# Kernel tuning notes

Hardware: AMD Instinct MI355X
Metric: run time of the kernel (lower is better)

## Reference

```python
"""One inference step of a 4-layer hybrid decoder trunk (post-norm DeepNorm, parallel gated branches).

Each layer:
  z = x @ w_in   (one combined projection; its columns are split among the attention q/k/v heads,
                  the HGRN2 q/f/i/output-gate heads and the two per-channel branch gates)
  A = sliding-window (128) GQA with learned per-head sinks, NoPE, banded 128-blocks   -> (.., 512)
  H = HGRN2 gated linear recurrence with state expansion (4 heads, 128x128 state)     -> (.., 512)
  m = (sigmoid(g_a) * (A @ w_up_attn) + sigmoid(g_h) * (H @ w_up_hgrn)) @ w_out
  x = LayerNorm(alpha * x + m);  x = LayerNorm(alpha * x + relu(x @ w_ff1)^2 @ w_ff2)

Inputs:
  x_prompt   (BATCH, SEQ, D_MODEL)            positions 0..SEQ-1
  x_sample   (DEC_BATCH, DEC_SEQ, D_MODEL)    positions PAST_LEN..PAST_LEN+DEC_SEQ-1
  cache_k, cache_v (DEPTH, DEC_BATCH, min(WINDOW, PAST_LEN), KV_HEADS, HEAD_DIM)  last window rows
  state_hgrn (DEPTH, DEC_BATCH, HG_HEADS, HG_DK, HG_DV)                          recurrent state
  weights stacked over DEPTH (see setup_inputs)
Outputs (tuple):
  y_prompt          (BATCH, SEQ, D_MODEL)
  y_sample          (DEC_BATCH, DEC_SEQ, D_MODEL)
  prompt_k_win      (DEPTH, BATCH, WINDOW, KV_HEADS, HEAD_DIM)      last WINDOW key rows of the prompt
  prompt_v_win      (DEPTH, BATCH, WINDOW, KV_HEADS, HEAD_DIM)
  prompt_hgrn_state (DEPTH, BATCH, HG_HEADS, HG_DK, HG_DV)
  sample_k_win      (DEPTH, DEC_BATCH, min(WINDOW, PAST_LEN), KV_HEADS, HEAD_DIM)  updated window buffer
  sample_v_win      (DEPTH, DEC_BATCH, min(WINDOW, PAST_LEN), KV_HEADS, HEAD_DIM)
  sample_hgrn_state (DEPTH, DEC_BATCH, HG_HEADS, HG_DK, HG_DV)
"""
import jax, jax.numpy as jnp
from jax import lax
import numpy as np

D_MODEL = 1024
BATCH = 4
SEQ = 4096
DEPTH = 4
DEC_BATCH = 128
DEC_SEQ = 4
PAST_LEN = 8192

WINDOW = 128
N_HEADS = 8
KV_HEADS = 2
HEAD_DIM = 64
Q_PER_KV = N_HEADS // KV_HEADS
ATT_WIDTH = N_HEADS * HEAD_DIM
HG_HEADS = 4
HG_DK = 128
HG_DV = 128
HG_KEY_WIDTH = HG_HEADS * HG_DK
HG_VAL_WIDTH = HG_HEADS * HG_DV
HG_CHUNK = 64
D_FF = 4 * D_MODEL
N_BRANCH = 2
SPLIT_SIZES = (ATT_WIDTH, KV_HEADS * HEAD_DIM, KV_HEADS * HEAD_DIM,
               HG_KEY_WIDTH, HG_KEY_WIDTH, HG_VAL_WIDTH, HG_VAL_WIDTH, N_BRANCH * D_MODEL)
IN_COLS = sum(SPLIT_SIZES)
DEEPNORM_ALPHA = (2 * DEPTH) ** 0.25
DEEPNORM_BETA = (8 * DEPTH) ** -0.25
LN_EPS = 1e-5
RMS_EPS = 1e-6
NEG_BIG = -1e30
LB_FLOOR = 1e-30


def _layer_norm(x, g, b):
    xf = x.astype(jnp.float32)
    mu = xf.mean(-1, keepdims=True)
    var = jnp.square(xf - mu).mean(-1, keepdims=True)
    y = (xf - mu) * lax.rsqrt(var + LN_EPS) * g.astype(jnp.float32) + b.astype(jnp.float32)
    return y.astype(x.dtype)


def _rms_norm(x, g):
    xf = x.astype(jnp.float32)
    return xf * lax.rsqrt(jnp.mean(jnp.square(xf), -1, keepdims=True) + RMS_EPS) * g.astype(jnp.float32)


def _sink_attention(q, k, v, mask, sink):
    s = jnp.einsum('...qkgd,...jkd->...kgqj', q.astype(jnp.float32), k.astype(jnp.float32)) * (HEAD_DIM ** -0.5)
    s = jnp.where(mask, s, NEG_BIG)
    snk = jnp.broadcast_to(sink.astype(jnp.float32).reshape(KV_HEADS, Q_PER_KV, 1, 1), s.shape[:-1] + (1,))
    p = jax.nn.softmax(jnp.concatenate([s, snk], axis=-1), axis=-1)[..., :-1]
    return jnp.einsum('...kgqj,...jkd->...qkgd', p, v.astype(jnp.float32))


def _window_attn_prompt(q, k, v, sink):
    B, S = q.shape[:2]
    nb = S // WINDOW
    qb = q.reshape(B, nb, WINDOW, KV_HEADS, Q_PER_KV, HEAD_DIM)

    def with_prev(t):
        t = t.reshape(B, nb, WINDOW, KV_HEADS, HEAD_DIM)
        prev = jnp.pad(t, ((0, 0), (1, 0), (0, 0), (0, 0), (0, 0)))[:, :-1]
        return jnp.concatenate([prev, t], axis=2)

    blk = jnp.arange(nb)[:, None, None]
    qi = jnp.arange(WINDOW)[None, :, None]
    kj = jnp.arange(2 * WINDOW)[None, None, :]
    diff = WINDOW + qi - kj
    kpos = (blk - 1) * WINDOW + kj
    mask = (diff >= 0) & (diff <= WINDOW) & (kpos >= 0)
    o = _sink_attention(qb, with_prev(k), with_prev(v), mask[None, :, None, None], sink)
    return o.reshape(B, S, ATT_WIDTH)


def _window_attn_sample(q, k_new, v_new, k_cache, v_cache, sink):
    B, T = q.shape[:2]
    W = k_cache.shape[1]
    kk = jnp.concatenate([k_cache.astype(k_new.dtype), k_new], axis=1)
    vv = jnp.concatenate([v_cache.astype(v_new.dtype), v_new], axis=1)
    qi = jnp.arange(T)[:, None]
    kj = jnp.arange(W + T)[None, :]
    diff = W + qi - kj
    mask = (diff >= 0) & (diff <= WINDOW)
    o = _sink_attention(q, kk, vv, mask, sink)
    return o.reshape(B, T, ATT_WIDTH), kk[:, T:], vv[:, T:]


def _hgrn_chunk(s0, q, k, v, logf):
    s0 = s0.astype(jnp.float32)
    C = q.shape[2]
    b = jnp.cumsum(logf, axis=2)
    o = jnp.einsum('bhtd,bhde->bhte', q * jnp.exp(b), s0)
    causal = jnp.tril(jnp.ones((C, C), dtype=bool))[None, None, :, :, None]
    diff = b[:, :, :, None, :] - b[:, :, None, :, :]
    decay = jnp.exp(jnp.where(causal, diff, NEG_BIG))
    att = jnp.einsum('bhtd,bhtsd,bhsd->bhts', q, decay, k)
    o = o + jnp.einsum('bhts,bhse->bhte', att, v)
    b_end = b[:, :, -1:, :]
    s_new = jnp.exp(b_end[:, :, 0, :])[..., None] * s0 + jnp.einsum('bhsd,bhse->bhde', k * jnp.exp(b_end - b), v)
    return s_new, o


def _hgrn_prompt(q, k, v, logf):
    B, S = q.shape[:2]
    nc = S // HG_CHUNK

    def to_chunks(t):
        return t.reshape(B, nc, HG_CHUNK, HG_HEADS, t.shape[-1]).transpose(1, 0, 3, 2, 4)

    s0 = jnp.zeros((B, HG_HEADS, HG_DK, HG_DV), jnp.float32)
    s_fin, o = lax.scan(lambda s, xs: _hgrn_chunk(s, *xs), s0,
                        (to_chunks(q), to_chunks(k), to_chunks(v), to_chunks(logf)))
    o = o.transpose(1, 0, 3, 2, 4).reshape(B, S, HG_HEADS, HG_DV)
    return o, s_fin


def _hgrn_sample(q, k, v, logf, state):
    tr = lambda t: t.transpose(0, 2, 1, 3)
    s_new, o = _hgrn_chunk(state, tr(q), tr(k), tr(v), tr(logf))
    return tr(o), s_new


def _layer(x, cache_k, cache_v, state, lb, w_in, b_gate, attn_sink, hg_norm_w,
           w_up_attn, w_up_hgrn, w_out, ln1_g, ln1_b, w_ff1, w_ff2, ln2_g, ln2_b):
    Bn, T, _ = x.shape
    z = x @ w_in
    offsets = [int(o) for o in np.cumsum(SPLIT_SIZES)[:-1]]
    aq, ak, av, hq, hf, hi, hg, gates = jnp.split(z, offsets, axis=-1)
    aq = aq.reshape(Bn, T, KV_HEADS, Q_PER_KV, HEAD_DIM)
    ak = ak.reshape(Bn, T, KV_HEADS, HEAD_DIM)
    av = av.reshape(Bn, T, KV_HEADS, HEAD_DIM)
    hf32 = hf.astype(jnp.float32)
    logf = jnp.logaddexp(jnp.log(jnp.maximum(lb, LB_FLOOR)), jnp.log1p(-lb) + jax.nn.log_sigmoid(hf32))
    hk = (1.0 - lb) * jax.nn.sigmoid(-hf32)
    hq32 = jax.nn.silu(hq.astype(jnp.float32))
    heads = lambda t, d: t.reshape(Bn, T, HG_HEADS, d)
    hq32, hk, logf = heads(hq32, HG_DK), heads(hk, HG_DK), heads(logf, HG_DK)
    hv = heads(hi.astype(jnp.float32), HG_DV)
    if cache_k is None:
        a_out = _window_attn_prompt(aq, ak, av, attn_sink)
        W = min(WINDOW, T)
        new_k, new_v = ak[:, T - W:], av[:, T - W:]
        h_o, new_s = _hgrn_prompt(hq32, hk, hv, logf)
    else:
        a_out, new_k, new_v = _window_attn_sample(aq, ak, av, cache_k, cache_v, attn_sink)
        h_o, new_s = _hgrn_sample(hq32, hk, hv, logf, state)
    h_out = (_rms_norm(h_o, hg_norm_w).reshape(Bn, T, HG_VAL_WIDTH)
             * jax.nn.silu(hg.astype(jnp.float32)))
    g = jax.nn.sigmoid(gates.astype(jnp.float32) + b_gate.astype(jnp.float32))
    g_a, g_h = g[..., :D_MODEL], g[..., D_MODEL:]
    merged = (g_a * (a_out.astype(x.dtype) @ w_up_attn).astype(jnp.float32)
              + g_h * (h_out.astype(x.dtype) @ w_up_hgrn).astype(jnp.float32))
    m = merged.astype(x.dtype) @ w_out
    x = _layer_norm(DEEPNORM_ALPHA * x + m, ln1_g, ln1_b)
    ff = jnp.square(jax.nn.relu(x @ w_ff1)) @ w_ff2
    x = _layer_norm(DEEPNORM_ALPHA * x + ff, ln2_g, ln2_b)
    return x, new_k, new_v, new_s


def setup_inputs(seed: int = 0) -> dict:
    key = jax.random.key(seed)
    ks = jax.random.split(key, 24)
    n = lambda k, shape, s=1.0: jax.random.normal(k, shape, jnp.float32) * s
    cw = min(WINDOW, PAST_LEN)
    return {
        "x_prompt": n(ks[0], (BATCH, SEQ, D_MODEL)),
        "x_sample": n(ks[1], (DEC_BATCH, DEC_SEQ, D_MODEL)),
        "cache_k": n(ks[2], (DEPTH, DEC_BATCH, cw, KV_HEADS, HEAD_DIM)),
        "cache_v": n(ks[3], (DEPTH, DEC_BATCH, cw, KV_HEADS, HEAD_DIM)),
        "state_hgrn": n(ks[4], (DEPTH, DEC_BATCH, HG_HEADS, HG_DK, HG_DV), 0.5),
        "w_in": n(ks[5], (DEPTH, D_MODEL, IN_COLS), D_MODEL ** -0.5),
        "b_gate": n(ks[6], (DEPTH, N_BRANCH * D_MODEL), 0.1),
        "attn_sink": n(ks[7], (DEPTH, N_HEADS), 0.5),
        "hgrn_lb_logits": n(ks[8], (DEPTH, HG_KEY_WIDTH), 0.5),
        "hgrn_norm_w": 1.0 + n(ks[9], (DEPTH, HG_DV), 0.1),
        "w_up_attn": n(ks[10], (DEPTH, ATT_WIDTH, D_MODEL), ATT_WIDTH ** -0.5),
        "w_up_hgrn": n(ks[11], (DEPTH, HG_VAL_WIDTH, D_MODEL), HG_VAL_WIDTH ** -0.5),
        "w_out": n(ks[12], (DEPTH, D_MODEL, D_MODEL), D_MODEL ** -0.5 * DEEPNORM_BETA),
        "ln1_g": 1.0 + n(ks[13], (DEPTH, D_MODEL), 0.1),
        "ln1_b": n(ks[14], (DEPTH, D_MODEL), 0.1),
        "w_ff1": n(ks[15], (DEPTH, D_MODEL, D_FF), D_MODEL ** -0.5),
        "w_ff2": n(ks[16], (DEPTH, D_FF, D_MODEL), D_FF ** -0.5 * DEEPNORM_BETA),
        "ln2_g": 1.0 + n(ks[17], (DEPTH, D_MODEL), 0.1),
        "ln2_b": n(ks[18], (DEPTH, D_MODEL), 0.1),
    }


def reference(x_prompt, x_sample, cache_k, cache_v, state_hgrn, w_in, b_gate, attn_sink,
              hgrn_lb_logits, hgrn_norm_w, w_up_attn, w_up_hgrn, w_out, ln1_g, ln1_b,
              w_ff1, w_ff2, ln2_g, ln2_b):
    p = jax.nn.softmax(hgrn_lb_logits.astype(jnp.float32), axis=0)
    lb_all = jnp.cumsum(p, axis=0) - p[0]
    xp, xs = x_prompt, x_sample
    pk, pv, ps, sk, sv, ss = [], [], [], [], [], []
    for l in range(DEPTH):
        wl = (w_in[l], b_gate[l], attn_sink[l], hgrn_norm_w[l], w_up_attn[l], w_up_hgrn[l],
              w_out[l], ln1_g[l], ln1_b[l], w_ff1[l], w_ff2[l], ln2_g[l], ln2_b[l])
        xp, k1, v1, s1 = _layer(xp, None, None, None, lb_all[l], *wl)
        xs, k2, v2, s2 = _layer(xs, cache_k[l], cache_v[l], state_hgrn[l], lb_all[l], *wl)
        pk.append(k1); pv.append(v1); ps.append(s1)
        sk.append(k2); sv.append(v2); ss.append(s2)
    return (xp, xs, jnp.stack(pk), jnp.stack(pv), jnp.stack(ps), jnp.stack(sk), jnp.stack(sv), jnp.stack(ss))
```

## Files before the change

kernel.hip:

```cpp
#include <hip/hip_runtime.h>
#include <hip/hip_cooperative_groups.h>
#include <cstdio>
#include <cstdint>
namespace cg = cooperative_groups;
namespace pg8 {
#define PG8_LAS __attribute__((address_space(3)))
typedef unsigned short bf16_t;
typedef short bf16x8 __attribute__((ext_vector_type(8)));
typedef float f32x4 __attribute__((ext_vector_type(4)));
typedef unsigned u32x4 __attribute__((ext_vector_type(4)));
constexpr int BM = 256, BK = 64, HALF = 128, HTB = HALF * BK * 2  , STAGE_BYTES = 8 * HTB, NXCD = 8, WGM = 8;

__host__ __device__ __forceinline__ int lds_byte(int r, int c) { const int st = (r >> 4) * 2 + (c >> 5), rr = r & 15, cc = c & 31, ob = rr * 64 + cc * 2; return st * 1024 + (ob ^ (((ob >> 9) & 1) << 5)); }
__host__ __device__ __forceinline__ void stage_rc(int b, int& R, int& C) { const int st = b / 1024, sb = b % 1024, swz = sb ^ (((sb >> 9) & 1) << 5); R = (st >> 1) * 16 + swz / 64; C = (st & 1) * 32 + (swz % 64) / 2; }
__host__ __device__ __forceinline__ int perm32(int rho) { const int n = rho >> 4, i = rho & 15; return 8 * (i >> 2) + 4 * n + (i & 3); }

struct Unit { int pm, pn; };
struct Gemm { const bf16_t* A; const bf16_t* Bt; int M, N, K, lda, ldb; };

struct StaticOrder {
    int nM, nN, nwg, G, c;
    __host__ __device__ void init(int M, int N, int G_, int c_) { nM = M / BM; nN = N / BM; nwg = nM * nN; G = G_; c = c_; }
    __host__ __device__ bool next(int i, Unit& u) const {
        const long L = (long)i * G + c; if (L >= nwg) return false;
// ... 106 lines not shown
                for (int m = 0; m < 4; ++m)
#pragma unroll
                    for (int n = 0; n < 2; ++n) acc[a][b][m][n] = (f32x4){0.f, 0.f, 0.f, 0.f};
        cur = nxt; cA = nA; cB = nB; ++ui;
        if constexpr (ALIGN_EPI) { if (wr == 1) PG8_BAR; }
    }
    PG8_WAIT_V(0);
    if constexpr (!ALIGN_EPI) { if (wr == 0) PG8_BAR; }
    PG8_BAR;
    if constexpr (Epi::AFTER_DRAIN) { E.fused(acc, cur, wr, wc, fr, fq, lds, wid, lane); S.done(cur); }
#undef PG8_SA
#undef PG8_SB
#undef PG8_STAGE
#undef PG8_LDA
#undef PG8_LDB
#undef PG8_MMA
#undef PG8_WAIT_V
#undef PG8_WAIT_L
#undef PG8_BAR
#undef PG8_SCHED
}
}


#define DI __device__ __forceinline__
#define LAS __attribute__((address_space(3)))
using pg8::bf16_t; using pg8::bf16x8; using pg8::f32x4; using pg8::u32x4;
typedef float f32x2 __attribute__((ext_vector_type(2)));
typedef unsigned u32x2 __attribute__((ext_vector_type(2)));
typedef __bf16 bf2_t __attribute__((ext_vector_type(2)));

constexpr int MP = 16384, MS = 512, MT = MP + MS;
constexpr int DM = 1024, NIN = 4864, FF = 4096, DEPTH = 4;
constexpr float ALPHA = 1.681792830507429f;
constexpr float LN_EPS = 1e-5f, RMS_EPS = 1e-6f;
constexpr int NWAVES = 8, NTHREADS = 512;
constexpr int LDS_BYTES = 147456;

constexpr size_t O_Y = 0, O_PK = (size_t)MT * DM, O_PV = O_PK + 262144, O_PS = O_PV + 262144, O_SK = O_PS + 1048576, O_SV = O_SK + 8388608, O_SS = O_SV + 8388608;

constexpr size_t MiB = 1u << 20;
constexpr size_t WS_LBT = 0;
constexpr size_t WS_WIN = 1 * MiB, WS_WUP = 11 * MiB, WS_WOUT = 13 * MiB, WS_WFF1 = 15 * MiB, WS_WFF2 = 23 * MiB;
constexpr size_t WS_X = 31 * MiB;
constexpr size_t WS_XB = 97 * MiB;
constexpr size_t WS_G = 130 * MiB;
constexpr size_t WS_AH = 196 * MiB;
constexpr size_t WS_R = 229 * MiB;
constexpr size_t WS_HB = WS_R;
constexpr size_t WS_Y = WS_R + 132 * MiB;
constexpr size_t WS_MG = WS_R;
constexpr size_t WS_LOGF = WS_R + 34 * MiB;
constexpr size_t WS_HQ = WS_R + 67 * MiB, WS_HK = WS_R + 84 * MiB, WS_HV = WS_R + 101 * MiB, WS_HG = WS_R + 118 * MiB;
constexpr size_t WS_DST = WS_R + 135 * MiB;
constexpr size_t WS_SB = WS_R + 199 * MiB;
constexpr size_t WS_AQ = 460 * MiB;
constexpr size_t WS_AK = 477 * MiB, WS_AV = 482 * MiB;
constexpr size_t WS_DEC = 487 * MiB;
constexpr size_t WS_END = 488 * MiB;

struct Params {
    const float *x_prompt, *x_sample, *cache_k, *cache_v, *state, *w_in, *b_gate, *sink, *lb_logits, *norm_w, *w_upa, *w_uph, *w_out, *ln1g, *ln1b, *w_ff1, *w_ff2, *ln2g, *ln2b;
    float* out; unsigned char* ws;
};

DI unsigned pk2(float lo, float hi) { f32x2 v = {lo, hi}; bf2_t b = __builtin_convertvector(v, bf2_t); return __builtin_bit_cast(unsigned, b); }
DI bf16_t f2bf(float x) { return (bf16_t)(pk2(x, 0.f) & 0xffffu); }
DI float bf2f(bf16_t h) { return __uint_as_float((unsigned)h << 16); }
DI float bflo(unsigned w) { return __uint_as_float(w << 16); }
DI float bfhi(unsigned w) { return __uint_as_float(w & 0xffff0000u); }
DI void st_bf16x8(bf16_t* p, f32x4 a, f32x4 b) { u32x4 w; w.x = pk2(a[0], a[1]); w.y = pk2(a[2], a[3]); w.z = pk2(b[0], b[1]); w.w = pk2(b[2], b[3]); *(u32x4*)p = w; }
DI void ld_bf16x8(const bf16_t* p, f32x4& a, f32x4& b) { const u32x4 w = *(const u32x4*)p; a = (f32x4){bflo(w.x), bfhi(w.x), bflo(w.y), bfhi(w.y)}; b = (f32x4){bflo(w.z), bfhi(w.z), bflo(w.w), bfhi(w.w)}; }
DI float sigm(float x) { return 1.f / (1.f + __expf(-x)); }
DI float silu(float x) { return x / (1.f + __expf(-x)); }
DI float wave_sum(float v) {
#pragma unroll
    for (int o = 1; o < 64; o <<= 1) v += __shfl_xor(v, o);
    return v;
}
#define MFMA16(a, b, c) __builtin_amdgcn_mfma_f32_16x16x32_bf16((a), (b), (c), 0, 0, 0)
#define LDS_WAIT() asm volatile("s_waitcnt lgkmcnt(0)" ::: "memory")

#define EPI_ARGS const f32x4 (&acc)[2][2][4][2], const pg8::Unit& u, int wr, int wc, int fr, int fq
#define EPI_ROWS _Pragma("unroll") for (int ai = 0; ai < 2; ++ai) _Pragma("unroll") for (int m = 0; m < 4; ++m)
#define EPI_ROW (u.pm * 256 + ai * 128 + wr * 64 + m * 16 + fr)
#define EPI_COL(bj) (u.pn * 256 + (bj) * 128 + wc * 32 + 8 * fq)

struct Epi1 {
    static constexpr bool PERM = true, AFTER_DRAIN = false;
    bf16_t *AQ, *AK, *AV, *HQ, *HK, *HV, *HG, *G; float* LOGF; const float* LBT; const float* bgate; float *pk, *pv, *sk, *sv;
    template <int bj, int n> DI void hf_part(EPI_ARGS) const {
        const int d0 = EPI_COL(bj) - 1280 + 4 * n;
        f32x4 lb[4];
#pragma unroll
        for (int j = 0; j < 4; ++j) lb[j] = *(const f32x4*)(LBT + (size_t)(d0 + j) * 4);
        EPI_ROWS { const size_t row = EPI_ROW; f32x4 lo, ko;
#pragma unroll
            for (int j = 0; j < 4; ++j) { const float hf = acc[ai][bj][m][n][j]; const f32x4 L = lb[j];
                const float ls = fminf(hf, 0.f) - __logf(1.f + __expf(-fabsf(hf)));
                const float bb = L[2] + ls, mx = fmaxf(L[1], bb); lo[j] = mx + __logf(1.f + __expf(-fabsf(L[1] - bb)));
                ko[j] = (1.f - L[0]) / (1.f + __expf(hf)); }
            *(f32x4*)(LOGF + row * 512 + d0) = lo;
            u32x2 w; w.x = pk2(ko[0], ko[1]); w.y = pk2(ko[2], ko[3]); *(u32x2*)(HK + row * 512 + d0) = w;
            asm volatile("" ::: "memory"); }
    }
    DI void operator()(EPI_ARGS) const {
        const int pn = u.pn;
        if (pn < 2) {
            EPI_ROWS { const size_t row = EPI_ROW;
#pragma unroll
                for (int bj = 0; bj < 2; ++bj) st_bf16x8(AQ + row * 512 + EPI_COL(bj), acc[ai][bj][m][0] * 0.125f, acc[ai][bj][m][1] * 0.125f); }
        } else if (pn == 2) {
            EPI_ROWS { const int row = EPI_ROW;
#pragma unroll
                for (int bj = 0; bj < 2; ++bj) { const int lc = wc * 32 + 8 * fq; const f32x4 v0 = acc[ai][bj][m][0], v1 = acc[ai][bj][m][1];
                    st_bf16x8((bj == 0 ? AK : AV) + (size_t)row * 128 + lc, v0, v1);
                    float* o = nullptr;
                    if (row < MP) { const int t = row & 4095, b = row >> 12; if (t >= 3968) o = (bj == 0 ? pk : pv) + (size_t)(b * 128 + t - 3968) * 128 + lc; }
                    else { const int r = row - MP; o = (bj == 0 ? sk : sv) + (size_t)((r >> 2) * 128 + 124 + (r & 3)) * 128 + lc; }
                    if (o) { *(f32x4*)o = v0; *(f32x4*)(o + 4) = v1; } } }
        } else if (pn < 5 || (pn >= 9 && pn < 11)) {
            bf16_t* dst = pn < 5 ? HQ : HG; const int cb = pn < 5 ? 768 : 2304;
            EPI_ROWS { const size_t row = EPI_ROW;
#pragma unroll
                for (int bj = 0; bj < 2; ++bj) { f32x4 v0 = acc[ai][bj][m][0], v1 = acc[ai][bj][m][1];
#pragma unroll
                    for (int j = 0; j < 4; ++j) { v0[j] = silu(v0[j]); v1[j] = silu(v1[j]); }
                    st_bf16x8(dst + row * 512 + (EPI_COL(bj) - cb), v0, v1); } }
        } else if (pn < 7) {
            hf_part<0, 0>(acc, u, wr, wc, fr, fq); hf_part<0, 1>(acc, u, wr, wc, fr, fq); hf_part<1, 0>(acc, u, wr, wc, fr, fq); hf_part<1, 1>(acc, u, wr, wc, fr, fq);
        } else if (pn < 9) {
            EPI_ROWS { const size_t row = EPI_ROW;
#pragma unroll
                for (int bj = 0; bj < 2; ++bj) st_bf16x8(HV + row * 512 + (EPI_COL(bj) - 1792), acc[ai][bj][m][0], acc[ai][bj][m][1]); }
        } else {
#pragma unroll
            for (int bj = 0; bj < 2; ++bj) { const int gc = EPI_COL(bj) - 2816; const f32x4 b0 = *(const f32x4*)(bgate + gc), b1 = *(const f32x4*)(bgate + gc + 4);
                EPI_ROWS { const size_t row = EPI_ROW; f32x4 v0 = acc[ai][bj][m][0] + b0, v1 = acc[ai][bj][m][1] + b1;
#pragma unroll
                    for (int j = 0; j < 4; ++j) { v0[j] = sigm(v0[j]); v1[j] = sigm(v1[j]); }
                    st_bf16x8(G + row * 2048 + gc, v0, v1); } }
        }
    }
};
struct EpiUp1 {
    static constexpr bool PERM = true, AFTER_DRAIN = false;
    const bf16_t* G; float* T;
    DI void operator()(EPI_ARGS) const {
        EPI_ROWS { const size_t row = EPI_ROW;
#pragma unroll
            for (int bj = 0; bj < 2; ++bj) { const int c = EPI_COL(bj); f32x4 g0, g1; ld_bf16x8(G + row * 2048 + c, g0, g1);
                *(f32x4*)(T + row * 1024 + c) = g0 * acc[ai][bj][m][0]; *(f32x4*)(T + row * 1024 + c + 4) = g1 * acc[ai][bj][m][1]; } asm volatile("" ::: "memory"); }
    }
};
struct EpiUp2 {
    static constexpr bool PERM = true, AFTER_DRAIN = false;
    const bf16_t* G; const float* T; bf16_t* MG;
    DI void operator()(EPI_ARGS) const {
        EPI_ROWS { const size_t row = EPI_ROW;
#pragma unroll
            for (int bj = 0; bj < 2; ++bj) { const int c = EPI_COL(bj); f32x4 g0, g1; ld_bf16x8(G + row * 2048 + 1024 + c, g0, g1);
                const f32x4 t0 = *(const f32x4*)(T + row * 1024 + c), t1 = *(const f32x4*)(T + row * 1024 + c + 4);
                st_bf16x8(MG + row * 1024 + c, t0 + g0 * acc[ai][bj][m][0], t1 + g1 * acc[ai][bj][m][1]); } asm volatile("" ::: "memory"); }
    }
};
struct EpiRes {
    static constexpr bool PERM = true, AFTER_DRAIN = false;
    const float* X; float* Y;
    DI void operator()(EPI_ARGS) const {
        EPI_ROWS { const size_t row = EPI_ROW;
#pragma unroll
            for (int bj = 0; bj < 2; ++bj) { const int c = EPI_COL(bj);
                const f32x4 x0 = *(const f32x4*)(X + row * 1024 + c), x1 = *(const f32x4*)(X + row * 1024 + c + 4);
                *(f32x4*)(Y + row * 1024 + c) = x0 * ALPHA + acc[ai][bj][m][0]; *(f32x4*)(Y + row * 1024 + c + 4) = x1 * ALPHA + acc[ai][bj][m][1]; } asm volatile("" ::: "memory"); }
    }
};
struct EpiRelu2 {
    static constexpr bool PERM = true, AFTER_DRAIN = false;
    bf16_t* HB;
    DI void operator()(EPI_ARGS) const {
        EPI_ROWS { const size_t row = EPI_ROW;
#pragma unroll
            for (int bj = 0; bj < 2; ++bj) { f32x4 v0 = acc[ai][bj][m][0], v1 = acc[ai][bj][m][1];
#pragma unroll
                for (int j = 0; j < 4; ++j) { const float a = fmaxf(v0[j], 0.f), b = fmaxf(v1[j], 0.f); v0[j] = a * a; v1[j] = b * b; }
                st_bf16x8(HB + row * 4096 + EPI_COL(bj), v0, v1); } asm volatile("" ::: "memory"); }
    }
};


template <int K, class Epi>
DI void sample_gemm_tiles(LAS unsigned char* lds, const bf16_t* A, int lda, const bf16_t* Bt, int ldb, int N, const Epi& E, int bid, int G, int tid) {
    const int wave = __builtin_amdgcn_readfirstlane(tid >> 6), lane = tid & 63, fr = lane & 15, fq = lane >> 4;
    constexpr int KSL = K / 8;
    const int ntiles = 16 * (N / 64), k0 = wave * KSL;
    LAS float* red = (LAS float*)lds;
    for (int t = bid; t < ntiles; t += G) {
        const int rb = t & 15, cb = t >> 4;
        const bf16_t* ap = A + (size_t)(rb * 32 + fr) * lda + k0 + 8 * fq;
        const bf16_t* bp = Bt + (size_t)(cb * 64 + fr) * ldb + k0 + 8 * fq;
        f32x4 acc[2][4];
#pragma unroll
        for (int m = 0; m < 2; ++m)
#pragma unroll
            for (int n = 0; n < 4; ++n) acc[m][n] = (f32x4){0.f, 0.f, 0.f, 0.f};
#pragma unroll 4
        for (int ks = 0; ks < KSL; ks += 32) {
            bf16x8 a[2], b[4];
#pragma unroll
            for (int m = 0; m < 2; ++m) a[m] = *(const bf16x8*)(ap + (size_t)m * 16 * lda + ks);
#pragma unroll
            for (int n = 0; n < 4; ++n) b[n] = *(const bf16x8*)(bp + (size_t)n * 16 * ldb + ks);
#pragma unroll
            for (int m = 0; m < 2; ++m)
#pragma unroll
                for (int n = 0; n < 4; ++n) acc[m][n] = MFMA16(b[n], a[m], acc[m][n]);
        }
        __syncthreads();
#pragma unroll
        for (int m = 0; m < 2; ++m)
#pragma unroll
            for (int n = 0; n < 4; ++n) *(LAS f32x4*)(red + (wave * 32 + 16 * m + fr) * 68 + 16 * n + 4 * fq) = acc[m][n];
        __syncthreads();
        const int row = tid >> 4, c4 = (tid & 15) * 4;
        f32x4 lo = {0.f, 0.f, 0.f, 0.f}, hi = {0.f, 0.f, 0.f, 0.f};
#pragma unroll
        for (int w = 0; w < 4; ++w) { lo += *(const LAS f32x4*)(red + (w * 32 + row) * 68 + c4); hi += *(const LAS f32x4*)(red + ((w + 4) * 32 + row) * 68 + c4); }
        E((size_t)(MP + rb * 32 + row), cb * 64 + c4, lo, hi);
    }
}
DI f32x4 ld_bf16x4(const bf16_t* p) { const u32x2 w = *(const u32x2*)p; return (f32x4){bflo(w.x), bfhi(w.x), bflo(w.y), bfhi(w.y)}; }
DI void st_bf16x4(bf16_t* p, f32x4 v) { u32x2 w; w.x = pk2(v[0], v[1]); w.y = pk2(v[2], v[3]); *(u32x2*)p = w; }
struct SEpiUp { const bf16_t* G; bf16_t* MG;
    DI void operator()(size_t row, int col, f32x4 lo, f32x4 hi) const { st_bf16x4(MG + row * 1024 + col, ld_bf16x4(G + row * 2048 + col) * lo + ld_bf16x4(G + row * 2048 + 1024 + col) * hi); } };
struct SEpiRes { const float* X; float* Y;
    DI void operator()(size_t row, int col, f32x4 lo, f32x4 hi) const { *(f32x4*)(Y + row * 1024 + col) = *(const f32x4*)(X + row * 1024 + col) * ALPHA + (lo + hi); } };
struct SEpiRelu2 { bf16_t* HB;
    DI void operator()(size_t row, int col, f32x4 lo, f32x4 hi) const { f32x4 v = lo + hi;
#pragma unroll
        for (int j = 0; j < 4; ++j) { const float a = fmaxf(v[j], 0.f); v[j] = a * a; }
        st_bf16x4(HB + row * 4096 + col, v); } };

constexpr int PARAM_LDS_OFF = 131072 + 1024;
struct Ctx {
    LAS unsigned char* lds0;
    DI unsigned long long ptr(int i) const { unsigned off = PARAM_LDS_OFF + 8 * i; asm volatile("" : "+s"(off));
        volatile LAS const unsigned* q = (volatile LAS const unsigned*)(lds0 + off);
        const unsigned lo = __builtin_amdgcn_readfirstlane(q[0]), hi = __builtin_amdgcn_readfirstlane(q[1]); return ((unsigned long long)hi << 32) | lo; }
    DI const float* in(int i) const { return (const float*)ptr(i); }
    DI float* out() const { return (float*)ptr(19); }
    DI unsigned char* ws() const { return (unsigned char*)ptr(20); }
#define CTXP(T, name, off) DI T* name() const { return (T*)(ws() + (off)); }
    CTXP(float, X, WS_X) CTXP(float, Y, WS_Y) CTXP(float, LOGF, WS_LOGF) CTXP(float, DST, WS_DST) CTXP(float, DEC, WS_DEC) CTXP(float, LBT, WS_LBT)
    CTXP(bf16_t, XB, WS_XB) CTXP(bf16_t, G, WS_G) CTXP(bf16_t, AH, WS_AH) CTXP(bf16_t, HB, WS_HB) CTXP(bf16_t, MG, WS_MG) CTXP(bf16_t, HQ, WS_HQ) CTXP(bf16_t, HK, WS_HK)
    CTXP(bf16_t, HV, WS_HV) CTXP(bf16_t, HG, WS_HG) CTXP(bf16_t, SB, WS_SB) CTXP(bf16_t, AQ, WS_AQ) CTXP(bf16_t, AK, WS_AK) CTXP(bf16_t, AV, WS_AV)
    CTXP(bf16_t, WIN, WS_WIN) CTXP(bf16_t, WUP, WS_WUP) CTXP(bf16_t, WOUT, WS_WOUT) CTXP(bf16_t, WFF1, WS_WFF1) CTXP(bf16_t, WFF2, WS_WFF2)
#undef CTXP
};
enum { I_XP = 0, I_XS, I_CK, I_CV, I_ST, I_WIN, I_BG, I_SINK, I_LB, I_NW, I_WUA, I_WUH, I_WOUT, I_L1G, I_L1B, I_WF1, I_WF2, I_L2G, I_L2B };

DI void transpose_item(const float* W, int N, bf16_t* WT, int ldt, int koff, LAS float* scr, int item, int lane) {
    const int nblk = N / 32, kb = item / nblk, nb = item % nblk, k0 = 64 * kb, n0 = 32 * nb;
#pragma unroll 8
// ... 228 lines not shown
        unsigned vw[8];
#pragma unroll
        for (int i = 0; i < 16; ++i) { const int t = 16 * seg + i; const float q = bf2f(qp[(size_t)i * 512]), k = bf2f(kp[(size_t)i * 512]);
            QS[t * 136 + d] = f2bf(q * __expf(bcs[i])); QM[t * 136 + d] = f2bf(q * __expf(bcs[i] - bmid)); KM[t * 136 + d] = f2bf(k * __expf(bmid - bcs[i])); }
#pragma unroll
        for (int i = 0; i < 8; ++i) vw[i] = (unsigned)vp[(size_t)(2 * i) * 512] | ((unsigned)vp[(size_t)(2 * i + 1) * 512] << 16);
        *(LAS u32x4*)(VT + d * 72 + 16 * seg) = (u32x4){vw[0], vw[1], vw[2], vw[3]}; *(LAS u32x4*)(VT + d * 72 + 16 * seg + 8) = (u32x4){vw[4], vw[5], vw[6], vw[7]};
    }
    __syncthreads();
    {
        const int mt = wave >> 1;
        bf16x8 af[4];
#pragma unroll
        for (int kk = 0; kk < 4; ++kk) af[kk] = *(const LAS bf16x8*)(QM + (16 * mt + fr) * 136 + 32 * kk + 8 * fq);
#pragma unroll
        for (int n2 = 0; n2 < 2; ++n2) { const int nt = (wave & 1) * 2 + n2; f32x4 a = {0.f, 0.f, 0.f, 0.f};
#pragma unroll
            for (int kk = 0; kk < 4; ++kk) a = MFMA16(af[kk], *(const LAS bf16x8*)(KM + (16 * nt + fr) * 136 + 32 * kk + 8 * fq), a);
#pragma unroll
            for (int i = 0; i < 4; ++i) { const int t = 16 * mt + 4 * fq + i, s = 16 * nt + fr; ATT[t * 72 + s] = f2bf(s <= t ? a[i] : 0.f); } }
    }
    __syncthreads();
    const int tt = wave & 3, eh = wave >> 2;
    bf16x8 qs[4], at[2];
#pragma unroll
    for (int kk = 0; kk < 4; ++kk) qs[kk] = *(const LAS bf16x8*)(QS + (16 * tt + fr) * 136 + 32 * kk + 8 * fq);
#pragma unroll
    for (int kk = 0; kk < 2; ++kk) at[kk] = *(const LAS bf16x8*)(ATT + (16 * tt + fr) * 72 + 32 * kk + 8 * fq);
    f32x4 o[4]; float ss = 0.f;
    const bf16_t* sb = c.SB() + (size_t)u * 16384;
#pragma unroll
    for (int j = 0; j < 4; ++j) { const int et = 4 * eh + j; f32x4 a = {0.f, 0.f, 0.f, 0.f};
#pragma unroll
        for (int kk = 0; kk < 4; ++kk) a = MFMA16(*(const bf16x8*)(sb + (16 * et + fr) * 128 + 32 * kk + 8 * fq), qs[kk], a);
#pragma unroll
        for (int kk = 0; kk < 2; ++kk) a = MFMA16(*(const LAS bf16x8*)(VT + (16 * et + fr) * 72 + 32 * kk + 8 * fq), at[kk], a);
        o[j] = a; ss += (a[0] * a[0] + a[1] * a[1]) + (a[2] * a[2] + a[3] * a[3]); }
    ss += __shfl_xor(ss, 16); ss += __shfl_xor(ss, 32);
    if (fq == 0) ssq[eh * 64 + 16 * tt + fr] = ss;
    __syncthreads();
    const float rinv = rsqrtf((ssq[16 * tt + fr] + ssq[64 + 16 * tt + fr]) * (1.f / 128.f) + RMS_EPS);
    const size_t row = (size_t)(r0 + 16 * tt + fr);
#pragma unroll
    for (int j = 0; j < 4; ++j) { const int e0 = 16 * (4 * eh + j) + 4 * fq;
        const u32x2 hw = *(const u32x2*)(c.HG() + row * 512 + h * 128 + e0); const f32x4 nw = *(const f32x4*)(normw_l + e0);
        const float r0_ = o[j][0] * rinv * nw[0] * bflo(hw.x), r1_ = o[j][1] * rinv * nw[1] * bfhi(hw.x), r2_ = o[j][2] * rinv * nw[2] * bflo(hw.y), r3_ = o[j][3] * rinv * nw[3] * bfhi(hw.y);
        u32x2 w; w.x = pk2(r0_, r1_); w.y = pk2(r2_, r3_); *(u32x2*)(c.AH() + row * 1024 + 512 + h * 128 + e0) = w; }
}
DI void hg_sample_unit(const Ctx& c, const float* normw_l, int l, int u, LAS unsigned char* lds, int tid) {
    const int wave = tid >> 6, lane = tid & 63;
    const int bs = u >> 2, h = u & 3;
    LAS float* red = (LAS float*)lds;
    LAS float* ssq = red + 4 * 16 * 128;
    const int dg = tid >> 5, e4 = (tid & 31) * 4;
    const float* sp = c.in(I_ST) + ((size_t)((l * 128 + bs) * 4 + h)) * 16384;
    float* so = c.out() + O_SS + ((size_t)((l * 128 + bs) * 4 + h)) * 16384;
    __syncthreads();
    f32x4 S[8];
#pragma unroll
    for (int dd = 0; dd < 8; ++dd) S[dd] = *(const f32x4*)(sp + (dg * 8 + dd) * 128 + e4);
#pragma unroll
    for (int t = 0; t < 4; ++t) { const size_t row = (size_t)(MP + bs * 4 + t);
        const u32x2 vw = *(const u32x2*)(c.HV() + row * 512 + h * 128 + e4); const f32x4 v = {bflo(vw.x), bfhi(vw.x), bflo(vw.y), bfhi(vw.y)};
        f32x4 po = {0.f, 0.f, 0.f, 0.f};
#pragma unroll
        for (int dd = 0; dd < 8; ++dd) { const size_t ix = row * 512 + h * 128 + dg * 8 + dd;
            const float f = __expf(c.LOGF()[ix]), k = bf2f(c.HK()[ix]), q = bf2f(c.HQ()[ix]);
            S[dd] = S[dd] * f + v * k; po = po + S[dd] * q; }
        *(LAS f32x4*)(red + (t * 16 + dg) * 128 + e4) = po; }
#pragma unroll
    for (int dd = 0; dd < 8; ++dd) *(f32x4*)(so + (dg * 8 + dd) * 128 + e4) = S[dd];
    __syncthreads();
    const int t = tid >> 7, e = tid & 127;
    float o = 0.f;
#pragma unroll
    for (int g = 0; g < 16; ++g) o += red[(t * 16 + g) * 128 + e];
    const float ss = wave_sum(o * o);
    if (lane == 0) ssq[wave] = ss;
    __syncthreads();
    const float rinv = rsqrtf((ssq[wave & ~1] + ssq[(wave & ~1) + 1]) * (1.f / 128.f) + RMS_EPS);
    const size_t row = (size_t)(MP + bs * 4 + t);
    c.AH()[row * 1024 + 512 + h * 128 + e] = f2bf(o * rinv * normw_l[e] * bf2f(c.HG()[row * 512 + h * 128 + e]));
}

#define OPQ_S(x) ({ int s_ = (x); asm volatile("" : "+s"(s_)); s_; })
#define OPAQUE_TID() ({ int t_ = threadIdx.x; asm volatile("" : "+v"(t_)); t_; })
#ifndef PHM
#define PHM 0xFFFFF
#endif
__global__ void __launch_bounds__(NTHREADS, 2) hybrid_fwd(Params p) {
    extern __shared__ __attribute__((aligned(16))) unsigned char lds_raw[];
    LAS unsigned char* lds = (LAS unsigned char*)lds_raw;
    cg::grid_group grid = cg::this_grid();
    const int tid = threadIdx.x, lane = tid & 63, wave = __builtin_amdgcn_readfirstlane(tid >> 6);
    const int G = gridDim.x, bid = blockIdx.x;
    const int gw = bid * NWAVES + wave, ngw = G * NWAVES;
    Ctx c; c.lds0 = lds;
    if (tid == 0) { LAS unsigned long long* w = (LAS unsigned long long*)(lds + PARAM_LDS_OFF);
        w[0] = (unsigned long long)p.x_prompt; w[1] = (unsigned long long)p.x_sample; w[2] = (unsigned long long)p.cache_k; w[3] = (unsigned long long)p.cache_v; w[4] = (unsigned long long)p.state;
        w[5] = (unsigned long long)p.w_in; w[6] = (unsigned long long)p.b_gate; w[7] = (unsigned long long)p.sink; w[8] = (unsigned long long)p.lb_logits; w[9] = (unsigned long long)p.norm_w;
        w[10] = (unsigned long long)p.w_upa; w[11] = (unsigned long long)p.w_uph; w[12] = (unsigned long long)p.w_out; w[13] = (unsigned long long)p.ln1g; w[14] = (unsigned long long)p.ln1b;
        w[15] = (unsigned long long)p.w_ff1; w[16] = (unsigned long long)p.w_ff2; w[17] = (unsigned long long)p.ln2g; w[18] = (unsigned long long)p.ln2b; w[19] = (unsigned long long)p.out; w[20] = (unsigned long long)p.ws; }
    __syncthreads();

    if (PHM & 1) convert_layer(c, 0, lds, gw, ngw, wave, lane);
    if (PHM & 1) for (int m = gw; m < MT; m += ngw) {
        const float* src = m < MP ? c.in(I_XP) + (size_t)m * DM : c.in(I_XS) + (size_t)(m - MP) * DM;
        ln_row(src, nullptr, nullptr, c.X() + (size_t)m * DM, c.XB() + (size_t)m * DM, nullptr, lane, false);
    }
    if (bid == 0) {
        const int d = tid;
        float z[4], mx = -3.0e38f;
#pragma unroll
        for (int l = 0; l < 4; ++l) { z[l] = c.in(I_LB)[l * 512 + d]; mx = fmaxf(mx, z[l]); }
        float s = 0.f;
#pragma unroll
        for (int l = 0; l < 4; ++l) { z[l] = expf(z[l] - mx); s += z[l]; }
        float cum = 0.f;
#pragma unroll
        for (int l = 0; l < 4; ++l) { const float lb = cum; cum += (l + 1 < 4) ? z[l + 1] / s : 0.f;
            float* o = c.LBT() + ((size_t)l * 512 + d) * 4; o[0] = lb; o[1] = logf(fmaxf(lb, 1e-30f)); o[2] = log1pf(-lb); o[3] = 0.f; }
    }
    grid.sync();

#pragma unroll 1
    for (int l = 0; l < DEPTH; ++l) {
        if (PHM & 2) {
            pg8::Gemm g{c.XB(), c.WIN(), MT, NIN, DM, DM, DM}; pg8::StaticOrder S; S.init(MT, NIN, OPQ_S(gridDim.x), OPQ_S(blockIdx.x));
            Epi1 E{c.AQ(), c.AK(), c.AV(), c.HQ(), c.HK(), c.HV(), c.HG(), c.G(), c.LOGF(), c.LBT() + (size_t)l * 2048, c.in(I_BG) + l * 2048,
                   c.out() + O_PK + (size_t)l * 65536, c.out() + O_PV + (size_t)l * 65536, c.out() + O_SK + (size_t)l * 2097152, c.out() + O_SV + (size_t)l * 2097152};
            pg8::gemm_phase<Epi1, pg8::StaticOrder, true, true>(lds, g, S, E);
        }
        grid.sync();
        for (int it = OPQ_S(blockIdx.x), G_ = OPQ_S(gridDim.x); it < 2048; it += G_) {
            if (it < 256) { if (PHM & 4) attn_prompt_unit(c, c.in(I_SINK) + l * 8, it, lds, OPAQUE_TID()); }
            else if (it < 512) { if (PHM & 8) attn_sample_unit(c, c.in(I_SINK) + l * 8, l, it - 256, lds, OPAQUE_TID()); }
            else if (it < 1536) { if (PHM & 16) hg_pass1_unit(c, it - 512, lds, OPAQUE_TID()); }
            else { if (PHM & 32) hg_sample_unit(c, c.in(I_NW) + l * 128, l, it - 1536, lds, OPAQUE_TID()); }
        }
        grid.sync();
        if (PHM & 64) hg_scan(c, c.out() + O_PS + (size_t)l * 262144, OPQ_S(blockIdx.x) * NTHREADS + OPAQUE_TID(), OPQ_S(gridDim.x) * NTHREADS);
        grid.sync();
        if (PHM & 128) for (int it = OPQ_S(blockIdx.x), G_ = OPQ_S(gridDim.x); it < 1024; it += G_) hg_pass3_unit(c, c.in(I_NW) + l * 128, it, lds, OPAQUE_TID());
        grid.sync();
        if (PHM & 256) {
            pg8::StaticOrder S; S.init(MP, DM, OPQ_S(gridDim.x), OPQ_S(blockIdx.x));
            { pg8::Gemm g{c.AH(), c.WUP(), MP, DM, 512, DM, DM}; EpiUp1 E{c.G(), c.Y()}; pg8::gemm_phase<EpiUp1, pg8::StaticOrder, true, true>(lds, g, S, E); }
            __syncthreads();
            { pg8::Gemm g{c.AH() + 512, c.WUP() + 512, MP, DM, 512, DM, DM}; EpiUp2 E{c.G(), c.Y(), c.MG()}; pg8::gemm_phase<EpiUp2, pg8::StaticOrder, true, true>(lds, g, S, E); }
            __syncthreads();
            { SEpiUp E{c.G(), c.MG()}; sample_gemm_tiles<1024, SEpiUp>(lds, c.AH() + (size_t)MP * 1024, 1024, c.WUP(), 1024, DM, E, OPQ_S(blockIdx.x), OPQ_S(gridDim.x), OPAQUE_TID()); }
        }
        grid.sync();
        if (PHM & 512) {
            pg8::Gemm g{c.MG(), c.WOUT(), MP, DM, DM, DM, DM}; pg8::StaticOrder S; S.init(MP, DM, OPQ_S(gridDim.x), OPQ_S(blockIdx.x));
            EpiRes E{c.X(), c.Y()}; pg8::gemm_phase<EpiRes, pg8::StaticOrder, true, true>(lds, g, S, E);
            __syncthreads();
            { SEpiRes E2{c.X(), c.Y()}; sample_gemm_tiles<1024, SEpiRes>(lds, c.MG() + (size_t)MP * 1024, 1024, c.WOUT(), 1024, DM, E2, OPQ_S(blockIdx.x), OPQ_S(gridDim.x), OPAQUE_TID()); }
        }
        grid.sync();
        if (PHM & 4096) for (int m = OPQ_S(gw), ngw_ = OPQ_S(ngw); m < MT; m += ngw_) ln_row(c.Y() + (size_t)m * DM, c.in(I_L1G) + l * DM, c.in(I_L1B) + l * DM, c.X() + (size_t)m * DM, c.XB() + (size_t)m * DM, nullptr, OPAQUE_TID() & 63, true);
        grid.sync();
        if (PHM & 1024) {
            pg8::Gemm g{c.XB(), c.WFF1(), MP, FF, DM, DM, DM}; pg8::StaticOrder S; S.init(MP, FF, OPQ_S(gridDim.x), OPQ_S(blockIdx.x));
            EpiRelu2 E{c.HB()}; pg8::gemm_phase<EpiRelu2, pg8::StaticOrder, true, true>(lds, g, S, E);
            __syncthreads();
            { SEpiRelu2 E2{c.HB()}; sample_gemm_tiles<1024, SEpiRelu2>(lds, c.XB() + (size_t)MP * 1024, 1024, c.WFF1(), 1024, FF, E2, OPQ_S(blockIdx.x), OPQ_S(gridDim.x), OPAQUE_TID()); }
        }
        grid.sync();
        if (PHM & 2048) {
            pg8::Gemm g{c.HB(), c.WFF2(), MP, DM, FF, FF, FF}; pg8::StaticOrder S; S.init(MP, DM, OPQ_S(gridDim.x), OPQ_S(blockIdx.x));
            EpiRes E{c.X(), c.Y()}; pg8::gemm_phase<EpiRes, pg8::StaticOrder, true, true>(lds, g, S, E);
            __syncthreads();
            { SEpiRes E2{c.X(), c.Y()}; sample_gemm_tiles<4096, SEpiRes>(lds, c.HB() + (size_t)MP * 4096, 4096, c.WFF2(), 4096, DM, E2, OPQ_S(blockIdx.x), OPQ_S(gridDim.x), OPAQUE_TID()); }
        }
        grid.sync();
        if (PHM & 4096) for (int m = OPQ_S(gw), ngw_ = OPQ_S(ngw); m < MT; m += ngw_) ln_row(c.Y() + (size_t)m * DM, c.in(I_L2G) + l * DM, c.in(I_L2B) + l * DM, c.X() + (size_t)m * DM, c.XB() + (size_t)m * DM,
                                                 l == DEPTH - 1 ? c.out() + O_Y + (size_t)m * DM : nullptr, OPAQUE_TID() & 63, true);
        if ((PHM & 1) && l + 1 < DEPTH) convert_layer(c, l + 1, lds, OPQ_S(gw), OPQ_S(ngw), wave, OPAQUE_TID() & 63);
        grid.sync();
    }
}

extern "C" void kernel_launch(void* const* d_in, const int* in_sizes, int n_in, void* d_out, int out_size, void* d_ws, size_t ws_size, hipStream_t stream) {
    static int grid = 0;
    if (grid == 0) {
        if (n_in != 19 || ws_size < WS_END) { fprintf(stderr, "kernel_launch: unexpected inputs (n_in %d, ws %zu, need %zu)\n", n_in, ws_size, (size_t)WS_END); grid = -1; return; }
        int dev = 0, cus = 0, per_cu = 0;
        hipGetDevice(&dev); hipDeviceGetAttribute(&cus, hipDeviceAttributeMultiprocessorCount, dev);
        hipFuncSetAttribute((const void*)hybrid_fwd, hipFuncAttributeMaxDynamicSharedMemorySize, LDS_BYTES);
        if (hipOccupancyMaxActiveBlocksPerMultiprocessor(&per_cu, (const void*)hybrid_fwd, NTHREADS, LDS_BYTES) != hipSuccess || per_cu < 1) { fprintf(stderr, "kernel_launch: occupancy query says %d\n", per_cu); per_cu = 1; }
        (void)hipGetLastError();
        grid = cus * 1;
        if (grid <= 0) grid = 256;
    }
    if (grid < 0) return;
    Params p{};
    p.x_prompt = (const float*)d_in[0]; p.x_sample = (const float*)d_in[1]; p.cache_k = (const float*)d_in[2]; p.cache_v = (const float*)d_in[3]; p.state = (const float*)d_in[4];
    p.w_in = (const float*)d_in[5]; p.b_gate = (const float*)d_in[6]; p.sink = (const float*)d_in[7]; p.lb_logits = (const float*)d_in[8]; p.norm_w = (const float*)d_in[9];
    p.w_upa = (const float*)d_in[10]; p.w_uph = (const float*)d_in[11]; p.w_out = (const float*)d_in[12]; p.ln1g = (const float*)d_in[13]; p.ln1b = (const float*)d_in[14];
    p.w_ff1 = (const float*)d_in[15]; p.w_ff2 = (const float*)d_in[16]; p.ln2g = (const float*)d_in[17]; p.ln2b = (const float*)d_in[18];
    p.out = (float*)d_out; p.ws = (unsigned char*)d_ws;
    void* args[] = {&p};
    hipError_t e = hipLaunchCooperativeKernel((const void*)hybrid_fwd, dim3(grid), dim3(NTHREADS), args, LDS_BYTES, stream);
    if (e != hipSuccess) fprintf(stderr, "kernel_launch: cooperative launch failed: %s (grid %d)\n", hipGetErrorString(e), grid);
}
```

Measured before the change: 5.092 ms.

## Replace cooperative grid.sync with hierarchical per-XCD atomic barrier

Result: faster. 4.292 ms (-15.7%).

```diff
diff --git a/kernel.hip b/kernel.hip
--- a/kernel.hip
+++ b/kernel.hip
@@ -212,6 +212,7 @@
 #define LDS_WAIT() asm volatile("s_waitcnt lgkmcnt(0)" ::: "memory")
 
 #define EPI_ARGS const f32x4 (&acc)[2][2][4][2], const pg8::Unit& u, int wr, int wc, int fr, int fq
+#define EPI_OPAQUE asm volatile("" : "+v"(fr), "+v"(fq))
 #define EPI_ROWS _Pragma("unroll") for (int ai = 0; ai < 2; ++ai) _Pragma("unroll") for (int m = 0; m < 4; ++m)
 #define EPI_ROW (u.pm * 256 + ai * 128 + wr * 64 + m * 16 + fr)
 #define EPI_COL(bj) (u.pn * 256 + (bj) * 128 + wc * 32 + 8 * fq)
@@ -235,6 +236,7 @@
             asm volatile("" ::: "memory"); }
     }
     DI void operator()(EPI_ARGS) const {
+        EPI_OPAQUE;
         const int pn = u.pn;
         if (pn < 2) {
             EPI_ROWS { const size_t row = EPI_ROW;
@@ -277,6 +279,7 @@
     static constexpr bool PERM = true, AFTER_DRAIN = false;
     const bf16_t* G; float* T;
     DI void operator()(EPI_ARGS) const {
+        EPI_OPAQUE;
         EPI_ROWS { const size_t row = EPI_ROW;
 #pragma unroll
             for (int bj = 0; bj < 2; ++bj) { const int c = EPI_COL(bj); f32x4 g0, g1; ld_bf16x8(G + row * 2048 + c, g0, g1);
@@ -287,6 +290,7 @@
     static constexpr bool PERM = true, AFTER_DRAIN = false;
     const bf16_t* G; const float* T; bf16_t* MG;
     DI void operator()(EPI_ARGS) const {
+        EPI_OPAQUE;
         EPI_ROWS { const size_t row = EPI_ROW;
 #pragma unroll
             for (int bj = 0; bj < 2; ++bj) { const int c = EPI_COL(bj); f32x4 g0, g1; ld_bf16x8(G + row * 2048 + 1024 + c, g0, g1);
@@ -298,6 +302,7 @@
     static constexpr bool PERM = true, AFTER_DRAIN = false;
     const float* X; float* Y;
     DI void operator()(EPI_ARGS) const {
+        EPI_OPAQUE;
         EPI_ROWS { const size_t row = EPI_ROW;
 #pragma unroll
             for (int bj = 0; bj < 2; ++bj) { const int c = EPI_COL(bj);
@@ -309,6 +314,7 @@
     static constexpr bool PERM = true, AFTER_DRAIN = false;
     bf16_t* HB;
     DI void operator()(EPI_ARGS) const {
+        EPI_OPAQUE;
         EPI_ROWS { const size_t row = EPI_ROW;
 #pragma unroll
             for (int bj = 0; bj < 2; ++bj) { f32x4 v0 = acc[ai][bj][m][0], v1 = acc[ai][bj][m][1];
@@ -703,6 +709,77 @@
     const size_t row = (size_t)(MP + bs * 4 + t);
     c.AH()[row * 1024 + 512 + h * 128 + e] = f2bf(o * rinv * normw_l[e] * bf2f(c.HG()[row * 512 + h * 128 + e]));
 }
+
+#define XB_TMO      128
+#define XB_XCNT(j)  (256  + 64 * (j))
+#define XB_XSUB(j)  (1280 + 64 * (j))
+#define XB_XGEN(j)  (2304 + 64 * (j))
+#define XB_TOP      3328
+#define XB_TOPGEN   3392
+#define XCD_BAR_WORDS 3456
+#define XB_SPIN_CAP (1u << 18)
+
+__device__ __forceinline__ unsigned xb_ld(unsigned* p)              { return __hip_atomic_load(p, __ATOMIC_RELAXED, __HIP_MEMORY_SCOPE_AGENT); }
+__device__ __forceinline__ unsigned xb_add(unsigned* p, unsigned v) { return __hip_atomic_fetch_add(p, v, __ATOMIC_RELAXED, __HIP_MEMORY_SCOPE_AGENT); }
+__device__ __forceinline__ unsigned xb_xcc_id() { return (unsigned)__builtin_amdgcn_s_getreg((3 << 11) | 20) & 0xFu; }
+#define XB_SPIN(cond, bar) do { unsigned _sp = 0; while (cond) { __builtin_amdgcn_s_sleep(1); \
+    if ((++_sp & 255u) == 0u) { if (xb_ld(&(bar)[XB_TMO])) break; if (_sp > XB_SPIN_CAP) { atomicAdd(&(bar)[XB_TMO], 1u); break; } } } } while (0)
+
+struct XcdBarrier {
+    unsigned* bar; unsigned x;
+    volatile LAS unsigned* st;
+};
+
+__device__ __forceinline__ XcdBarrier xcd_barrier_post(unsigned* bar, volatile LAS unsigned* st) {
+    XcdBarrier b; b.bar = bar; b.x = xb_xcc_id(); b.st = st;
+    if (threadIdx.x == 0) (void)xb_add(&bar[XB_XCNT(b.x)], 1u);
+    return b;
+}
+__device__ __forceinline__ void xcd_barrier_complete(unsigned* bar, unsigned x, unsigned& nloc, unsigned& nx) {
+    const unsigned G = gridDim.x * gridDim.y * gridDim.z;
+    unsigned sum, cnt, mine, sp = 0u;
+    for (;;) {
+        sum = 0u; cnt = 0u; mine = 0u;
+#pragma unroll
+        for (unsigned j = 0; j < 16; ++j) { const unsigned c = xb_ld(&bar[XB_XCNT(j)]); sum += c; cnt += (c > 0u) ? 1u : 0u; mine = (j == x) ? c : mine; }
+        if (sum == G) break;
+        __builtin_amdgcn_s_sleep(1);
+        if ((++sp & 255u) == 0u) { if (xb_ld(&bar[XB_TMO])) break; if (sp > XB_SPIN_CAP) { atomicAdd(&bar[XB_TMO], 1u); break; } }
+    }
+    nloc = mine > 0u ? mine : 1u; nx = cnt > 0u ? cnt : 1u;
+}
+
+__device__ __forceinline__ void xcd_barrier(const XcdBarrier& b) {
+    asm volatile("s_waitcnt vmcnt(0)" ::: "memory");
+    __syncthreads();
+    if (threadIdx.x == 0) {
+        unsigned* bar = b.bar;
+        __builtin_amdgcn_s_waitcnt(0);
+        unsigned nloc = b.st[0], nx = b.st[1];
+        if (nloc == 0u) { xcd_barrier_complete(bar, b.x, nloc, nx); b.st[0] = nloc; b.st[1] = nx; }
+        const unsigned old = xb_add(&bar[XB_XSUB(b.x)], 1u);
+        const unsigned gen = old / nloc;
+        if (old + 1u == (gen + 1u) * nloc) {
+            __builtin_amdgcn_fence(__ATOMIC_RELEASE, "agent");
+            asm volatile("s_waitcnt vmcnt(0)" ::: "memory");
+            const unsigned og = xb_add(&bar[XB_TOP], 1u);
+            const unsigned tg = og / nx;
+            if (og + 1u == (tg + 1u) * nx) xb_add(&bar[XB_TOPGEN], 1u);
+            else XB_SPIN(xb_ld(&bar[XB_TOPGEN]) == tg, bar);
+            __builtin_amdgcn_fence(__ATOMIC_ACQUIRE, "agent");
+            xb_add(&bar[XB_XGEN(b.x)], 1u);
+            asm volatile("s_waitcnt vmcnt(0)" ::: "memory");
+        } else {
+            XB_SPIN(xb_ld(&bar[XB_XGEN(b.x)]) == gen, bar);
+            __builtin_amdgcn_fence(__ATOMIC_ACQUIRE, "agent");
+            asm volatile("s_waitcnt vmcnt(0)" ::: "memory");
+        }
+    }
+    __syncthreads();
+}
+
+constexpr size_t WS_BAR = 65536;
+constexpr int BAR_LDS_OFF = 131072 + 512;
 
 #define OPQ_S(x) ({ int s_ = (x); asm volatile("" : "+s"(s_)); s_; })
 #define OPAQUE_TID() ({ int t_ = threadIdx.x; asm volatile("" : "+v"(t_)); t_; })
@@ -722,8 +799,10 @@
         w[5] = (unsigned long long)p.w_in; w[6] = (unsigned long long)p.b_gate; w[7] = (unsigned long long)p.sink; w[8] = (unsigned long long)p.lb_logits; w[9] = (unsigned long long)p.norm_w;
         w[10] = (unsigned long long)p.w_upa; w[11] = (unsigned long long)p.w_uph; w[12] = (unsigned long long)p.w_out; w[13] = (unsigned long long)p.ln1g; w[14] = (unsigned long long)p.ln1b;
         w[15] = (unsigned long long)p.w_ff1; w[16] = (unsigned long long)p.w_ff2; w[17] = (unsigned long long)p.ln2g; w[18] = (unsigned long long)p.ln2b; w[19] = (unsigned long long)p.out; w[20] = (unsigned long long)p.ws; }
-    __syncthreads();
-
+    if (tid == 0) { ((volatile LAS unsigned*)(lds + BAR_LDS_OFF))[0] = 0u; ((volatile LAS unsigned*)(lds + BAR_LDS_OFF))[1] = 0u; }
+    __syncthreads();
+
+    if (bid == 0) { unsigned* bw = (unsigned*)(c.ws() + WS_BAR); for (int i = tid; i < XCD_BAR_WORDS; i += NTHREADS) bw[i] = 0u; }
     if (PHM & 1) convert_layer(c, 0, lds, gw, ngw, wave, lane);
     if (PHM & 1) for (int m = gw; m < MT; m += ngw) {
         const float* src = m < MP ? c.in(I_XP) + (size_t)m * DM : c.in(I_XS) + (size_t)(m - MP) * DM;
@@ -743,6 +822,8 @@
             float* o = c.LBT() + ((size_t)l * 512 + d) * 4; o[0] = lb; o[1] = logf(fmaxf(lb, 1e-30f)); o[2] = log1pf(-lb); o[3] = 0.f; }
     }
     grid.sync();
+    (void)xcd_barrier_post((unsigned*)(c.ws() + WS_BAR), (volatile LAS unsigned*)(lds + BAR_LDS_OFF));
+#define XBAR() do { XcdBarrier xb_; xb_.bar = (unsigned*)(c.ws() + WS_BAR); xb_.x = xb_xcc_id(); xb_.st = (volatile LAS unsigned*)(lds + BAR_LDS_OFF); xcd_barrier(xb_); } while (0)
 
 #pragma unroll 1
     for (int l = 0; l < DEPTH; ++l) {
@@ -752,18 +833,18 @@
                    c.out() + O_PK + (size_t)l * 65536, c.out() + O_PV + (size_t)l * 65536, c.out() + O_SK + (size_t)l * 2097152, c.out() + O_SV + (size_t)l * 2097152};
             pg8::gemm_phase<Epi1, pg8::StaticOrder, true, true>(lds, g, S, E);
         }
-        grid.sync();
+        XBAR();
         for (int it = OPQ_S(blockIdx.x), G_ = OPQ_S(gridDim.x); it < 2048; it += G_) {
             if (it < 256) { if (PHM & 4) attn_prompt_unit(c, c.in(I_SINK) + l * 8, it, lds, OPAQUE_TID()); }
             else if (it < 512) { if (PHM & 8) attn_sample_unit(c, c.in(I_SINK) + l * 8, l, it - 256, lds, OPAQUE_TID()); }
             else if (it < 1536) { if (PHM & 16) hg_pass1_unit(c, it - 512, lds, OPAQUE_TID()); }
             else { if (PHM & 32) hg_sample_unit(c, c.in(I_NW) + l * 128, l, it - 1536, lds, OPAQUE_TID()); }
         }
-        grid.sync();
+        XBAR();
         if (PHM & 64) hg_scan(c, c.out() + O_PS + (size_t)l * 262144, OPQ_S(blockIdx.x) * NTHREADS + OPAQUE_TID(), OPQ_S(gridDim.x) * NTHREADS);
-        grid.sync();
+        XBAR();
         if (PHM & 128) for (int it = OPQ_S(blockIdx.x), G_ = OPQ_S(gridDim.x); it < 1024; it += G_) hg_pass3_unit(c, c.in(I_NW) + l * 128, it, lds, OPAQUE_TID());
-        grid.sync();
+        XBAR();
         if (PHM & 256) {
             pg8::StaticOrder S; S.init(MP, DM, OPQ_S(gridDim.x), OPQ_S(blockIdx.x));
             { pg8::Gemm g{c.AH(), c.WUP(), MP, DM, 512, DM, DM}; EpiUp1 E{c.G(), c.Y()}; pg8::gemm_phase<EpiUp1, pg8::StaticOrder, true, true>(lds, g, S, E); }
@@ -772,34 +853,34 @@
             __syncthreads();
             { SEpiUp E{c.G(), c.MG()}; sample_gemm_tiles<1024, SEpiUp>(lds, c.AH() + (size_t)MP * 1024, 1024, c.WUP(), 1024, DM, E, OPQ_S(blockIdx.x), OPQ_S(gridDim.x), OPAQUE_TID()); }
         }
-        grid.sync();
+        XBAR();
         if (PHM & 512) {
             pg8::Gemm g{c.MG(), c.WOUT(), MP, DM, DM, DM, DM}; pg8::StaticOrder S; S.init(MP, DM, OPQ_S(gridDim.x), OPQ_S(blockIdx.x));
             EpiRes E{c.X(), c.Y()}; pg8::gemm_phase<EpiRes, pg8::StaticOrder, true, true>(lds, g, S, E);
             __syncthreads();
             { SEpiRes E2{c.X(), c.Y()}; sample_gemm_tiles<1024, SEpiRes>(lds, c.MG() + (size_t)MP * 1024, 1024, c.WOUT(), 1024, DM, E2, OPQ_S(blockIdx.x), OPQ_S(gridDim.x), OPAQUE_TID()); }
         }
-        grid.sync();
+        XBAR();
         if (PHM & 4096) for (int m = OPQ_S(gw), ngw_ = OPQ_S(ngw); m < MT; m += ngw_) ln_row(c.Y() + (size_t)m * DM, c.in(I_L1G) + l * DM, c.in(I_L1B) + l * DM, c.X() + (size_t)m * DM, c.XB() + (size_t)m * DM, nullptr, OPAQUE_TID() & 63, true);
-        grid.sync();
+        XBAR();
         if (PHM & 1024) {
             pg8::Gemm g{c.XB(), c.WFF1(), MP, FF, DM, DM, DM}; pg8::StaticOrder S; S.init(MP, FF, OPQ_S(gridDim.x), OPQ_S(blockIdx.x));
             EpiRelu2 E{c.HB()}; pg8::gemm_phase<EpiRelu2, pg8::StaticOrder, true, true>(lds, g, S, E);
             __syncthreads();
             { SEpiRelu2 E2{c.HB()}; sample_gemm_tiles<1024, SEpiRelu2>(lds, c.XB() + (size_t)MP * 1024, 1024, c.WFF1(), 1024, FF, E2, OPQ_S(blockIdx.x), OPQ_S(gridDim.x), OPAQUE_TID()); }
         }
-        grid.sync();
+        XBAR();
         if (PHM & 2048) {
             pg8::Gemm g{c.HB(), c.WFF2(), MP, DM, FF, FF, FF}; pg8::StaticOrder S; S.init(MP, DM, OPQ_S(gridDim.x), OPQ_S(blockIdx.x));
             EpiRes E{c.X(), c.Y()}; pg8::gemm_phase<EpiRes, pg8::StaticOrder, true, true>(lds, g, S, E);
             __syncthreads();
             { SEpiRes E2{c.X(), c.Y()}; sample_gemm_tiles<4096, SEpiRes>(lds, c.HB() + (size_t)MP * 4096, 4096, c.WFF2(), 4096, DM, E2, OPQ_S(blockIdx.x), OPQ_S(gridDim.x), OPAQUE_TID()); }
         }
-        grid.sync();
+        XBAR();
         if (PHM & 4096) for (int m = OPQ_S(gw), ngw_ = OPQ_S(ngw); m < MT; m += ngw_) ln_row(c.Y() + (size_t)m * DM, c.in(I_L2G) + l * DM, c.in(I_L2B) + l * DM, c.X() + (size_t)m * DM, c.XB() + (size_t)m * DM,
                                                  l == DEPTH - 1 ? c.out() + O_Y + (size_t)m * DM : nullptr, OPAQUE_TID() & 63, true);
         if ((PHM & 1) && l + 1 < DEPTH) convert_layer(c, l + 1, lds, OPQ_S(gw), OPQ_S(ngw), wave, OPAQUE_TID() & 63);
-        grid.sync();
+        XBAR();
     }
 }
 
```
